# Performance work log

Measured on AMD Instinct MI355X. Metric: run time of the kernel, lower is better.

Reference implementation:

```python
"""Hybrid bidirectional encoder trunk (DEPTH layers), applied with shared weights to two request groups.

Per layer (pre-RMSNorm everywhere, plain residual adds):
  h = x + 1/2 * SwiGLU_1(rms(x))                       (macaron half-step FFN)
  u = rms(h) @ W_in                                    (one combined input projection, columns partitioned)
  mix = concat[ MLA(u_mla) , HGRN2_bidir(u_hgrn) ]     (parallel head groups, 512 + 512 = 1024 wide)
  h = h + mix @ W_o                                    (one output projection)
  h = h + 1/2 * SwiGLU_2(rms(h))                       (macaron half-step FFN)
  h = h + sigmoid(rms(h) @ W_pg) * (p[l] @ W_pp)       (per-layer input embedding)
final RMSNorm.

Inputs:  x_prompt (BATCH, SEQ, D_MODEL), x_sample (DEC_BATCH, DEC_SEQ, D_MODEL),
         p_prompt (DEPTH, BATCH, SEQ, 256), p_sample (DEPTH, DEC_BATCH, DEC_SEQ, 256), weights.
Outputs: (y_prompt (BATCH, SEQ, D_MODEL), y_sample (DEC_BATCH, DEC_SEQ, D_MODEL)).
"""
import math
import jax, jax.numpy as jnp
from jax import lax

D_MODEL = 1024
BATCH = 2
SEQ = 16384
DEPTH = 1
DEC_BATCH = 16
DEC_SEQ = 4096

PLE_DIM = 256
D_FF = 2816
EPS = 1e-6
MLA_HEADS = 8
QK_NOPE = 64
QK_ROPE = 32
V_HEAD = 64
Q_LORA = 384
KV_LORA = 256
MLA_WIDTH = MLA_HEADS * V_HEAD
ROPE_BASE = 10000.0
Q_BLOCK = 128
HG_HEADS = 4
HG_DK = 128
HG_DV = 128
HG_KDIM = HG_HEADS * HG_DK
HG_WIDTH = HG_HEADS * HG_DV
CHUNK = 64
D_MIX = MLA_WIDTH + HG_WIDTH
IN_SIZES = (Q_LORA, KV_LORA, QK_ROPE, HG_KDIM, HG_WIDTH, HG_KDIM, HG_KDIM, HG_WIDTH)
D_IN = Q_LORA + KV_LORA + QK_ROPE + 3 * HG_KDIM + 2 * HG_WIDTH


def _rms(x, g):
    xf = x.astype(jnp.float32)
    y = xf * lax.rsqrt(jnp.mean(xf * xf, axis=-1, keepdims=True) + EPS)
    return y.astype(x.dtype) * g


def _swiglu(x, wg, wu, wd):
    return (jax.nn.silu(x @ wg) * (x @ wu)) @ wd


def _rope(x, cos, sin):
    x1, x2 = jnp.split(x, 2, axis=-1)
    return jnp.concatenate([x1 * cos - x2 * sin, x1 * sin + x2 * cos], axis=-1)


def _split_cols(u):
    out = []
    start = 0
    for n in IN_SIZES:
        out.append(u[..., start:start + n])
        start += n
    return out


def _mla(c_q, c_kv, k_r, q_norm, kv_norm, w_uq, w_uk, w_uv):
    """Bidirectional multi-head latent attention. c_q (B,S,Q_LORA), c_kv (B,S,KV_LORA), k_r (B,S,QK_ROPE)."""
    B, S, _ = c_q.shape
    q = (_rms(c_q, q_norm) @ w_uq).reshape(B, S, MLA_HEADS, QK_NOPE + QK_ROPE)
    q_nope, q_rope = q[..., :QK_NOPE], q[..., QK_NOPE:]
    ckv = _rms(c_kv, kv_norm)
    k_nope = (ckv @ w_uk).reshape(B, S, MLA_HEADS, QK_NOPE)
    v = (ckv @ w_uv).reshape(B, S, MLA_HEADS, V_HEAD)
    inv_freq = jnp.exp(jnp.arange(0, QK_ROPE, 2, dtype=jnp.float32) * (-math.log(ROPE_BASE) / QK_ROPE))
    ang = jnp.arange(S, dtype=jnp.float32)[:, None] * inv_freq[None, :]
    cos = jnp.cos(ang).astype(c_q.dtype)
    sin = jnp.sin(ang).astype(c_q.dtype)
    q_rope = _rope(q_rope, cos[:, None, :], sin[:, None, :])
    k_r = _rope(k_r, cos, sin)
    nb = S // Q_BLOCK
    qn = q_nope.reshape(B, nb, Q_BLOCK, MLA_HEADS, QK_NOPE).transpose(1, 0, 2, 3, 4)
    qr = q_rope.reshape(B, nb, Q_BLOCK, MLA_HEADS, QK_ROPE).transpose(1, 0, 2, 3, 4)
    scale = (QK_NOPE + QK_ROPE) ** -0.5

    def block(args):
        qn_b, qr_b = args
        s = (jnp.einsum('bqhd,bkhd->bhqk', qn_b, k_nope)
             + jnp.einsum('bqhr,bkr->bhqk', qr_b, k_r))
        pr = jax.nn.softmax(s.astype(jnp.float32) * scale, axis=-1).astype(v.dtype)
        return jnp.einsum('bhqk,bkhd->bqhd', pr, v)

    o = lax.map(block, (qn, qr))
    return o.transpose(1, 0, 2, 3, 4).reshape(B, S, MLA_WIDTH)


def _hgrn_chunk_scan(q, k, v, logf):
    """S_t = diag(f_t) S_{t-1} + k_t v_t^T, o_t = S_t^T q_t, chunkwise. q,k,logf (B,H,S,DK); v (B,H,S,DV)."""
    B, H, S, dk = q.shape
    dv = v.shape[-1]
    n = S // CHUNK

    def chunks(t):
        return t.reshape(B, H, n, CHUNK, t.shape[-1]).transpose(2, 0, 1, 3, 4)

    lower = jnp.tril(jnp.ones((CHUNK, CHUNK), dtype=bool))[:, :, None]

    def step(state, inp):
        qc, kc, vc, gc = inp
        b = jnp.cumsum(gc, axis=2)
        o_inter = jnp.einsum('bhtk,bhkv->bhtv', qc * jnp.exp(b), state)
        diff = b[:, :, :, None, :] - b[:, :, None, :, :]
        dec = jnp.exp(jnp.where(lower, diff, -jnp.inf))
        a = jnp.einsum('bhtsk,bhsk->bhts', qc[:, :, :, None, :] * dec, kc)
        o = o_inter + jnp.einsum('bhts,bhsv->bhtv', a, vc)
        b_last = b[:, :, -1:, :]
        state = (jnp.exp(b_last[:, :, 0, :])[..., None] * state
                 + jnp.einsum('bhsk,bhsv->bhkv', kc * jnp.exp(b_last - b), vc))
        return state, o

    state0 = jnp.zeros((B, H, dk, dv), jnp.float32)
    _, o = lax.scan(step, state0, (chunks(q), chunks(k), chunks(v), chunks(logf)))
    return o.transpose(1, 2, 0, 3, 4).reshape(B, H, S, dv)


def _hgrn(h_q, h_i, h_ff, h_fb, h_g, lb_f, lb_b, o_norm):
    """Bidirectional HGRN2 head group; returns (B,S,HG_WIDTH)."""
    B, S, _ = h_q.shape

    def heads(t):
        return t.astype(jnp.float32).reshape(B, S, HG_HEADS, -1).transpose(0, 2, 1, 3)

    q = heads(jax.nn.silu(h_q))
    v = heads(h_i)

    def decay(h_f, lb):
        z = h_f.astype(jnp.float32)
        lb = lb.astype(jnp.float32)
        f = lb + (1.0 - lb) * jax.nn.sigmoid(z)
        return heads((1.0 - lb) * jax.nn.sigmoid(-z)), heads(jnp.log(f))

    k_f, g_f = decay(h_ff, lb_f)
    k_b, g_b = decay(h_fb, lb_b)
    o_fwd = _hgrn_chunk_scan(q, k_f, v, g_f)
    o_bwd = jnp.flip(_hgrn_chunk_scan(jnp.flip(q, axis=2), jnp.flip(k_b, axis=2),
                                      jnp.flip(v, axis=2), jnp.flip(g_b, axis=2)), axis=2)
    o = o_fwd + o_bwd
    o = (o * lax.rsqrt(jnp.mean(o * o, axis=-1, keepdims=True) + EPS)
         * o_norm.astype(jnp.float32).reshape(HG_HEADS, 1, HG_DV))
    o = o.transpose(0, 2, 1, 3).reshape(B, S, HG_WIDTH).astype(h_q.dtype)
    return o * jax.nn.silu(h_g)


def _trunk(x, p, ffn1_norm, ffn1_wg, ffn1_wu, ffn1_wd, mix_norm, w_in, q_norm, w_uq,
           kv_norm, w_uk, w_uv, hg_lb, hg_norm, w_o, ffn2_norm, ffn2_wg, ffn2_wu, ffn2_wd,
           ple_norm, w_ple_gate, w_ple_proj, final_norm):
    lb = jnp.cumsum(jax.nn.softmax(hg_lb.astype(jnp.float32), axis=1), axis=1)
    h = x
    for l in range(DEPTH):
        h = h + 0.5 * _swiglu(_rms(h, ffn1_norm[l]), ffn1_wg[l], ffn1_wu[l], ffn1_wd[l])
        u = _rms(h, mix_norm[l]) @ w_in[l]
        c_q, c_kv, k_r, h_q, h_i, h_ff, h_fb, h_g = _split_cols(u)
        mix = jnp.concatenate([
            _mla(c_q, c_kv, k_r, q_norm[l], kv_norm[l], w_uq[l], w_uk[l], w_uv[l]),
            _hgrn(h_q, h_i, h_ff, h_fb, h_g, lb[0, l], lb[1, l], hg_norm[l]),
        ], axis=-1)
        h = h + mix @ w_o[l]
        h = h + 0.5 * _swiglu(_rms(h, ffn2_norm[l]), ffn2_wg[l], ffn2_wu[l], ffn2_wd[l])
        gate = jax.nn.sigmoid(_rms(h, ple_norm[l]) @ w_ple_gate[l])
        h = h + gate * (p[l].astype(h.dtype) @ w_ple_proj[l])
    return _rms(h, final_norm)


def setup_inputs(seed: int = 0) -> dict:
    key = jax.random.key(seed)
    ks = jax.random.split(key, 32)
    f32 = jnp.float32

    def nrm(k, shape, fan_in):
        return jax.random.normal(k, shape, f32) * (fan_in ** -0.5)

    def gain(k, shape):
        return 1.0 + 0.05 * jax.random.normal(k, shape, f32)

    L = DEPTH
    return {
        "x_prompt": jax.random.normal(ks[0], (BATCH, SEQ, D_MODEL), f32),
        "x_sample": jax.random.normal(ks[1], (DEC_BATCH, DEC_SEQ, D_MODEL), f32),
        "p_prompt": jax.random.normal(ks[2], (DEPTH, BATCH, SEQ, PLE_DIM), f32),
        "p_sample": jax.random.normal(ks[3], (DEPTH, DEC_BATCH, DEC_SEQ, PLE_DIM), f32),
        "ffn1_norm": gain(ks[4], (L, D_MODEL)),
        "ffn1_wg": nrm(ks[5], (L, D_MODEL, D_FF), D_MODEL),
        "ffn1_wu": nrm(ks[6], (L, D_MODEL, D_FF), D_MODEL),
        "ffn1_wd": nrm(ks[7], (L, D_FF, D_MODEL), D_FF),
        "mix_norm": gain(ks[8], (L, D_MODEL)),
        "w_in": nrm(ks[9], (L, D_MODEL, D_IN), D_MODEL),
        "q_norm": gain(ks[10], (L, Q_LORA)),
        "w_uq": nrm(ks[11], (L, Q_LORA, MLA_HEADS * (QK_NOPE + QK_ROPE)), Q_LORA),
        "kv_norm": gain(ks[12], (L, KV_LORA)),
        "w_uk": nrm(ks[13], (L, KV_LORA, MLA_HEADS * QK_NOPE), KV_LORA),
        "w_uv": nrm(ks[14], (L, KV_LORA, MLA_HEADS * V_HEAD), KV_LORA),
        "hg_lb": 0.5 * jax.random.normal(ks[15], (2, L + 1, HG_KDIM), f32),
        "hg_norm": gain(ks[16], (L, HG_WIDTH)),
        "w_o": nrm(ks[17], (L, D_MIX, D_MODEL), D_MIX),
        "ffn2_norm": gain(ks[18], (L, D_MODEL)),
        "ffn2_wg": nrm(ks[19], (L, D_MODEL, D_FF), D_MODEL),
        "ffn2_wu": nrm(ks[20], (L, D_MODEL, D_FF), D_MODEL),
        "ffn2_wd": nrm(ks[21], (L, D_FF, D_MODEL), D_FF),
        "ple_norm": gain(ks[22], (L, D_MODEL)),
        "w_ple_gate": nrm(ks[23], (L, D_MODEL, D_MODEL), D_MODEL),
        "w_ple_proj": nrm(ks[24], (L, PLE_DIM, D_MODEL), PLE_DIM),
        "final_norm": gain(ks[25], (D_MODEL,)),
    }


def reference(x_prompt, x_sample, p_prompt, p_sample, ffn1_norm, ffn1_wg, ffn1_wu, ffn1_wd,
              mix_norm, w_in, q_norm, w_uq, kv_norm, w_uk, w_uv, hg_lb, hg_norm, w_o,
              ffn2_norm, ffn2_wg, ffn2_wu, ffn2_wd, ple_norm, w_ple_gate, w_ple_proj, final_norm):
    w = (ffn1_norm, ffn1_wg, ffn1_wu, ffn1_wd, mix_norm, w_in, q_norm, w_uq, kv_norm, w_uk, w_uv,
         hg_lb, hg_norm, w_o, ffn2_norm, ffn2_wg, ffn2_wu, ffn2_wd, ple_norm, w_ple_gate,
         w_ple_proj, final_norm)
    y_prompt = _trunk(x_prompt, p_prompt, *w)
    y_sample = _trunk(x_sample, p_sample, *w)
    return (y_prompt, y_sample)
```

## Files before the change

kernel.hip:

```cpp
#include <hip/hip_runtime.h>
#include <hip/hip_cooperative_groups.h>
#include <cstdio>
#include <cstdint>
namespace cg = cooperative_groups;

constexpr int DM = 1024, T_P = 32768, T_ALL = 98304, S_P = 16384, S_S = 4096;
constexpr int DFF = 2816, NGU = 5632, NIN = 3328, NMLA = 768, NHG = 2560, PLE = 256;
constexpr float EPS = 1e-6f;
__device__ __forceinline__ int row_pos(int row) { return row < T_P ? (row & (S_P - 1)) : (row & (S_S - 1)); }

namespace pg8 {
#define PG8_LAS __attribute__((address_space(3)))
typedef unsigned short bf16_t;
typedef short bf16x8 __attribute__((ext_vector_type(8)));
typedef float f32x4 __attribute__((ext_vector_type(4)));
typedef unsigned u32x4 __attribute__((ext_vector_type(4)));
constexpr int BM = 256, BK = 64, HALF = 128, HTB = HALF * BK * 2  , STAGE_BYTES = 8 * HTB, NXCD = 8, WGM = 8;

__host__ __device__ __forceinline__ int lds_byte(int r, int c) { const int st = (r >> 4) * 2 + (c >> 5), rr = r & 15, cc = c & 31, ob = rr * 64 + cc * 2; return st * 1024 + (ob ^ (((ob >> 9) & 1) << 5)); }
__host__ __device__ __forceinline__ void stage_rc(int b, int& R, int& C) { const int st = b / 1024, sb = b % 1024, swz = sb ^ (((sb >> 9) & 1) << 5); R = (st >> 1) * 16 + swz / 64; C = (st & 1) * 32 + (swz % 64) / 2; }
__host__ __device__ __forceinline__ int perm32(int rho) { const int n = rho >> 4, i = rho & 15; return 8 * (i >> 2) + 4 * n + (i & 3); }

struct Unit { int pm, pn; };
struct Gemm { const bf16_t* A; const bf16_t* Bt; int M, N, K, lda, ldb; };

struct StaticOrder {
    int nM, nN, nwg, G, c;
    __host__ __device__ void init(int M, int N, int G_, int c_) { nM = M / BM; nN = N / BM; nwg = nM * nN; G = G_; c = c_; }
    __host__ __device__ bool next(int i, Unit& u) const {
        const long L = (long)i * G + c; if (L >= nwg) return false;
        int wgid = (int)L; { const int q = nwg / NXCD, r = nwg % NXCD, xcd = wgid % NXCD, off = wgid / NXCD; wgid = (xcd < r ? xcd * (q + 1) : r * (q + 1) + (xcd - r) * q) + off; }
        const int nig = WGM * nN, gid = wgid / nig, fm = gid * WGM, gsz = (nM - fm) < WGM ? (nM - fm) : WGM;
        u.pm = fm + ((wgid % nig) % gsz); u.pn = (wgid % nig) / gsz; return true;
    }
    __device__ __forceinline__ void a_ready(const Unit&) const {}
    __device__ __forceinline__ void done(const Unit&) const {}
};
__device__ __forceinline__ unsigned cvt_pk_bf16(float lo, float hi) { unsigned r; asm volatile("v_cvt_pk_bf16_f32 %0, %1, %2" : "=v"(r) : "v"(lo), "v"(hi)); return r; }
typedef unsigned u32x2 __attribute__((ext_vector_type(2)));
__device__ __forceinline__ float bf2f(unsigned short h) { return __uint_as_float(((unsigned)h) << 16); }
__device__ __forceinline__ float fsigmoid(float x) { return __builtin_amdgcn_rcpf(1.0f + __expf(-x)); }
__device__ __forceinline__ float row_sum4(float s) { s += __shfl_xor(s, 16); s += __shfl_xor(s, 32); return s; }

struct EpiSwiGLU {
    static constexpr bool PERM = true, AFTER_DRAIN = false;
    bf16_t* O; const float* ss;
    __device__ __forceinline__ void operator()(const f32x4 (&acc)[2][2][4][2], const Unit& u, int wr, int wc, int fr, int fq) const {
        const int row0 = u.pm * BM + wr * 64 + fr; const int col0 = u.pn * HALF + wc * 32 + 8 * fq;
#pragma unroll
        for (int ai = 0; ai < 2; ++ai)
#pragma unroll
            for (int m = 0; m < 4; ++m) { const int row = row0 + ai * HALF + m * 16; const float r = rsqrtf(ss[row] * (1.0f / 1024.0f) + 1e-6f);
                float v[8];
#pragma unroll
                for (int n = 0; n < 2; ++n)
#pragma unroll
                    for (int j = 0; j < 4; ++j) { const float g = acc[ai][0][m][n][j] * r, uu = acc[ai][1][m][n][j] * r; v[n * 4 + j] = g * fsigmoid(g) * uu; }
                u32x4 w; w.x = cvt_pk_bf16(v[0], v[1]); w.y = cvt_pk_bf16(v[2], v[3]); w.z = cvt_pk_bf16(v[4], v[5]); w.w = cvt_pk_bf16(v[6], v[7]);
                *(u32x4*)(O + (size_t)row * 2816 + col0) = w; }
    }
};
template <int MODE> struct EpiRes {
    static constexpr bool PERM = false, AFTER_DRAIN = false;
    const float* xp; const float* xs; float* out; bf16_t* hb; float* ssout; const float* ssin; const bf16_t* proj;
    __device__ __forceinline__ void operator()(const f32x4 (&acc)[2][2][4][2], const Unit& u, int wr, int wc, int fr, int fq) const {
        const int row0 = u.pm * BM + wr * 64 + fr; const int col0 = u.pn * BM + wc * 32 + 4 * fq;
#pragma unroll
        for (int ai = 0; ai < 2; ++ai)
#pragma unroll
            for (int m = 0; m < 4; ++m) { const int row = row0 + ai * HALF + m * 16; float sq = 0.f; float r3 = 0.f;
                if (MODE == 3) r3 = rsqrtf(ssin[row] * (1.0f / 1024.0f) + 1e-6f);
#pragma unroll
                for (int bj = 0; bj < 2; ++bj)
#pragma unroll
                    for (int n = 0; n < 2; ++n) { const int col = col0 + bj * HALF + n * 16; const size_t off = (size_t)row * 1024 + col; f32x4 b, v;
                        if (MODE == 0) { b = (row < 32768) ? *(const f32x4*)(xp + off) : *(const f32x4*)(xs + (off - (size_t)32768 * 1024)); v = b + acc[ai][bj][m][n] * 0.5f; }
                        else if (MODE == 1) { const u32x2 hb2 = *(const u32x2*)(hb + off); b[0] = __uint_as_float(hb2.x << 16); b[1] = __uint_as_float(hb2.x & 0xffff0000u); b[2] = __uint_as_float(hb2.y << 16); b[3] = __uint_as_float(hb2.y & 0xffff0000u); v = b + acc[ai][bj][m][n]; }
                        else if (MODE == 2) { b = *(const f32x4*)(out + off); v = b + acc[ai][bj][m][n] * 0.5f; }
                        else { b = *(const f32x4*)(out + off); const u32x2 p2 = *(const u32x2*)(proj + off); f32x4 pr; pr[0] = __uint_as_float(p2.x << 16); pr[1] = __uint_as_float(p2.x & 0xffff0000u); pr[2] = __uint_as_float(p2.y << 16); pr[3] = __uint_as_float(p2.y & 0xffff0000u);
                            const f32x4 a = acc[ai][bj][m][n] * r3; f32x4 gt; gt[0] = fsigmoid(a[0]); gt[1] = fsigmoid(a[1]); gt[2] = fsigmoid(a[2]); gt[3] = fsigmoid(a[3]); v = b + gt * pr; }
                        sq += (v[0] * v[0] + v[1] * v[1]) + (v[2] * v[2] + v[3] * v[3]);
                        if (MODE != 0) *(f32x4*)(out + off) = v;
                        if (MODE != 3) { u32x2 w; w.x = cvt_pk_bf16(v[0], v[1]); w.y = cvt_pk_bf16(v[2], v[3]); *(u32x2*)(hb + off) = w; } }
                sq = row_sum4(sq);
                if (fq == 0) atomicAdd(ssout + row, sq); }
    }
};
struct EpiWin {
    static constexpr bool PERM = false, AFTER_DRAIN = false;
    bf16_t* umla; bf16_t* uhg; bf16_t* kr; const float* ss1; float* ssq; float* sskv; const float* ropec; const float* ropes;
    __device__ __forceinline__ void operator()(const f32x4 (&acc)[2][2][4][2], const Unit& u, int wr, int wc, int fr, int fq) const {
        const int row0 = u.pm * BM + wr * 64 + fr; const int pn = u.pn;
        bf16_t* dst; int ld, colt;
        if (pn < 3) { dst = umla; ld = 768; colt = pn * BM; } else { dst = uhg; ld = 2560; colt = (pn - 3) * BM; }
        const int col0 = colt + wc * 32 + 4 * fq;
#pragma unroll
        for (int ai = 0; ai < 2; ++ai)
#pragma unroll
            for (int m = 0; m < 4; ++m) { const int row = row0 + ai * HALF + m * 16; const float r = rsqrtf(ss1[row] * (1.0f / 1024.0f) + 1e-6f);
                float sq0 = 0.f, sq1 = 0.f; f32x4 v[2][2];
#pragma unroll
                for (int bj = 0; bj < 2; ++bj)
#pragma unroll
                    for (int n = 0; n < 2; ++n) { v[bj][n] = acc[ai][bj][m][n] * r; const f32x4 x = v[bj][n]; const float s = (x[0] * x[0] + x[1] * x[1]) + (x[2] * x[2] + x[3] * x[3]); if (bj == 0) sq0 += s; else sq1 += s;
                        u32x2 w; w.x = cvt_pk_bf16(x[0], x[1]); w.y = cvt_pk_bf16(x[2], x[3]); *(u32x2*)(dst + (size_t)row * ld + col0 + bj * HALF + n * 16) = w; }
                if (pn < 3) { float s = (pn == 1) ? sq0 : (sq0 + sq1); s = row_sum4(s); if (fq == 0) atomicAdd((pn == 2 ? sskv : ssq) + row, s); }
                if (pn == 1 && wc == 0) {
                    const int pos = row_pos(row); const f32x4 cs = *(const f32x4*)(ropec + pos * 16 + 4 * fq), sn = *(const f32x4*)(ropes + pos * 16 + 4 * fq);
                    const f32x4 x1 = v[1][0], x2 = v[1][1]; const f32x4 o1 = x1 * cs - x2 * sn, o2 = x1 * sn + x2 * cs;
                    u32x2 w1, w2; w1.x = cvt_pk_bf16(o1[0], o1[1]); w1.y = cvt_pk_bf16(o1[2], o1[3]); w2.x = cvt_pk_bf16(o2[0], o2[1]); w2.y = cvt_pk_bf16(o2[2], o2[3]);
                    *(u32x2*)(kr + (size_t)row * 32 + 4 * fq) = w1; *(u32x2*)(kr + (size_t)row * 32 + 16 + 4 * fq) = w2; } }
    }
};
struct EpiBf {
    static constexpr bool PERM = true, AFTER_DRAIN = false;
    bf16_t* O0; bf16_t* O1; int ld; int split; const float* ss; float inv_n; float mul;
    __device__ __forceinline__ void operator()(const f32x4 (&acc)[2][2][4][2], const Unit& u, int wr, int wc, int fr, int fq) const {
        const int row0 = u.pm * BM + wr * 64 + fr; bf16_t* base = O0; int colt = u.pn * BM; if (u.pn >= split) { base = O1; colt = (u.pn - split) * BM; }
        const int col0 = colt + wc * 32 + 8 * fq;
#pragma unroll
        for (int ai = 0; ai < 2; ++ai)
#pragma unroll
            for (int m = 0; m < 4; ++m) { const int row = row0 + ai * HALF + m * 16; const float r = (ss ? rsqrtf(ss[row] * inv_n + 1e-6f) : 1.0f) * mul;
#pragma unroll
                for (int bj = 0; bj < 2; ++bj) { const f32x4 v0 = acc[ai][bj][m][0] * r, v1 = acc[ai][bj][m][1] * r;
                    u32x4 w; w.x = cvt_pk_bf16(v0[0], v0[1]); w.y = cvt_pk_bf16(v0[2], v0[3]); w.z = cvt_pk_bf16(v1[0], v1[1]); w.w = cvt_pk_bf16(v1[2], v1[3]);
                    *(u32x4*)(base + (size_t)row * ld + col0 + bj * HALF) = w; } }
    }
};
template <class Epi, class Sched, bool ALIGN_EPI = false, bool SP2 = false>
__device__ __forceinline__ void gemm_phase(PG8_LAS unsigned char* lds, const Gemm g, const Sched& S, const Epi& E) {
    int tid_ = threadIdx.x; asm volatile("" : "+v"(tid_)); const int tid = tid_, wid = __builtin_amdgcn_readfirstlane(tid >> 6), lane = tid & 63, wr = wid >> 2, wc = wid & 3, fr = lane & 15, fq = lane >> 4;
    const int K = g.K, nt = K / BK;
    unsigned voffA[2], voffB[2];
#pragma unroll
    for (int i = 0; i < 2; ++i) { int R, C; stage_rc(tid * 16 + i * 8192, R, C); const int Rb = Epi::PERM ? ((R & ~31) + perm32(R & 31)) : R;
// ... 367 lines not shown
        const bf16x8 av = *(const bf16x8*)(QH + SWZ256(32 * th + r32, cb)); const bf16x8 bv = *(const bf16x8*)(ST + SWZ256(32 * vb + r32, cb));
        o = __builtin_amdgcn_mfma_f32_32x32x16_bf16(av, bv, o, 0, 0, 0); }
#pragma unroll
      for (int r = 0; r < 16; ++r) { const int t2 = tau0 + ci * 64 + 32 * th + crow(r, hi); const int tok = dir ? (S - 1 - t2) : t2;
        OPd[(size_t)(rowbase + tok) * 512 + h * 128 + 32 * vb + r32] = o[r]; }
      } else { if (tid < 128) dseg *= DD[tid]; }
#pragma unroll
      for (int i = 0; i < 2; ++i) { const int kb = 2 * th + i; const float dk = DD[32 * kb + r32];
#pragma unroll
        for (int r = 0; r < 16; ++r) sacc[i][r] *= dk;
#pragma unroll
        for (int ks = 0; ks < 4; ++ks) { const int cb = (16 * ks + 8 * hi) * 2;
          const bf16x8 av = *(const bf16x8*)(VT + SWZ128(32 * vb + r32, cb)); const bf16x8 bv = *(const bf16x8*)(KT + SWZ128(32 * kb + r32, cb));
          sacc[i] = __builtin_amdgcn_mfma_f32_32x32x16_bf16(av, bv, sacc[i], 0, 0, 0); } }
    }
    __syncthreads();
    if (MODE == 3) { const int th = wid >> 2, vb = wid & 3;
#pragma unroll
      for (int i = 0; i < 2; ++i) { const int kb = 2 * th + i;
#pragma unroll
        for (int r = 0; r < 16; ++r) *(bf16_t*)(ST + SWZ256(32 * vb + crow(r, hi), 2 * (32 * kb + r32))) = (bf16_t)(cvtpk(sacc[i][r], 0.f) & 0xffffu); } }
  }
  if (MODE == 1) {
#pragma unroll
    for (int i = 0; i < 2; ++i)
#pragma unroll
      for (int r = 0; r < 16; ++r) slot_out[(32 * (wid & 3) + crow(r, hi)) * 128 + 32 * (2 * (wid >> 2) + i) + r32] = sacc[i][r];
    if (tid < 128) dseg_out[tid] = dseg;
  }
  __syncthreads();
}
#undef SWZ256
#undef SWZ128
}
typedef unsigned short bf16_t;
typedef float f32x4 __attribute__((ext_vector_type(4)));
typedef unsigned u32x4 __attribute__((ext_vector_type(4)));
typedef unsigned u32x2 __attribute__((ext_vector_type(2)));
typedef short bf16x8 __attribute__((ext_vector_type(8)));
#define LAS __attribute__((address_space(3)))
constexpr size_t MiB = 1u << 20;
constexpr size_t WS_SS = 0;
constexpr size_t WS_ROPEC = 4 * MiB, WS_ROPES = 5 * MiB;
constexpr size_t WS_W1GU = 16 * MiB, WS_W1D = 27 * MiB, WS_WIN = 33 * MiB, WS_WUQ = 40 * MiB, WS_WUKV = 41 * MiB, WS_WO = 42 * MiB, WS_W2GU = 44 * MiB, WS_W2D = 55 * MiB, WS_WPG = 61 * MiB, WS_WPP = 63 * MiB;
constexpr size_t WS_HB = 64 * MiB;
constexpr size_t WS_BIG = 256 * MiB;
constexpr size_t WS_UHG = WS_BIG, WS_UMLA = WS_BIG + 480 * MiB, WS_MIX = WS_BIG + 480 * MiB, WS_ACT = WS_BIG, WS_PROJ = WS_BIG;
constexpr size_t WS_PB = 928 * MiB;
constexpr size_t WS_SLOT = 976 * MiB;
constexpr size_t WS_DSEG = 8 * MiB;
constexpr size_t WS_END = 1024 * MiB;
constexpr size_t DO_Q = 0, DO_KN = 144 * MiB, DO_V = 240 * MiB, DO_KR = 336 * MiB;
constexpr int LDS_BYTES = 147456;

struct Params {
  const float* in[26];
  float* out; unsigned char* ws;
};

__device__ __forceinline__ unsigned f2bf(float f) { unsigned u = __builtin_bit_cast(unsigned, f); return (u + 0x7fffu + ((u >> 16) & 1u)) >> 16; }
__device__ __forceinline__ unsigned pk2(float lo, float hi) { return f2bf(lo) | (f2bf(hi) << 16); }
__device__ __forceinline__ float wave_sum(float v) {
#pragma unroll
  for (int o = 1; o < 64; o <<= 1) v += __shfl_xor(v, o);
  return v;
}
__device__ __forceinline__ void prep_item(const float* W, int ld, int col0, const float* fold, bf16_t* WT, int K, int n0, int k0, float* scr, int lane) {
#pragma unroll 8
  for (int i = 0; i < 32; ++i) { const int kk = 2 * i + (lane >> 5); float v = 0.f; if (W) { v = W[(size_t)(k0 + kk) * ld + col0 + (lane & 31)]; if (fold) v *= fold[k0 + kk]; } scr[kk * 33 + (lane & 31)] = v; }
  asm volatile("s_waitcnt lgkmcnt(0)" ::: "memory");
  const int c = lane & 7;
#pragma unroll
  for (int j = 0; j < 4; ++j) { const int n = (lane >> 3) + 8 * j; const float* s = scr + (8 * c) * 33 + n;
    u32x4 o; o.x = pk2(s[0 * 33], s[1 * 33]); o.y = pk2(s[2 * 33], s[3 * 33]); o.z = pk2(s[4 * 33], s[5 * 33]); o.w = pk2(s[6 * 33], s[7 * 33]);
    *(u32x4*)(WT + (size_t)(n0 + n) * K + k0 + 8 * c) = o; }
  asm volatile("s_waitcnt lgkmcnt(0)" ::: "memory");
}
__device__ __forceinline__ void sincos_d(double x, float& s, float& c) {
  const double TWO_PI = 6.283185307179586476925286766559, INV_2PI = 0.15915494309189533576888376337251;
  double k = __builtin_rint(x * INV_2PI); double r = x - k * TWO_PI;
  const double HALF_PI = 1.5707963267948966192313216916398;
  double q = __builtin_rint(r * 0.63661977236758134308); double y = r - q * HALF_PI; int qi = ((int)q) & 3;
  double y2 = y * y;
  double sp = y * (1.0 + y2 * (-1.0 / 6 + y2 * (1.0 / 120 + y2 * (-1.0 / 5040 + y2 * (1.0 / 362880 + y2 * (-1.0 / 39916800 + y2 * (1.0 / 6227020800.0)))))));
  double cp = 1.0 + y2 * (-0.5 + y2 * (1.0 / 24 + y2 * (-1.0 / 720 + y2 * (1.0 / 40320 + y2 * (-1.0 / 3628800 + y2 * (1.0 / 479001600.0 + y2 * (-1.0 / 87178291200.0)))))));
  double ss, cc;
  if (qi == 0) { ss = sp; cc = cp; } else if (qi == 1) { ss = cp; cc = -sp; } else if (qi == 2) { ss = -sp; cc = -cp; } else { ss = -cp; cc = sp; }
  s = (float)ss; c = (float)cc;
}

__device__ __forceinline__ void p0_prologue(const Params& P, unsigned char* ws, char* lds) {
  int tid_ = threadIdx.x; asm volatile("" : "+v"(tid_)); const int tid = tid_, lane = tid & 63, wave = tid >> 6;
  const int gw = blockIdx.x * 8 + wave, NGW = gridDim.x * 8;
  float* scr = (float*)(lds + wave * 16384);
  constexpr int NJ = 10;
  const int jN[NJ] = {NGU, 1024, NIN, 768, 1024, 1024, NGU, 1024, 1024, 1024};
  const int jK[NJ] = {1024, DFF, 1024, 384, 256, 1024, 1024, DFF, 1024, 256};
  int total = 0;
#pragma unroll
  for (int j = 0; j < NJ; ++j) total += (jN[j] / 32) * (jK[j] / 64);
  for (int it = gw; it < total; it += NGW) {
    int r = it, job = 0;
#pragma unroll
    for (int j = 0; j < NJ; ++j) { const int cnt = (jN[j] / 32) * (jK[j] / 64); if (job == j && r >= cnt) { r -= cnt; job = j + 1; } }
    int N = 0, K = 0;
#pragma unroll
// ... 7 lines not shown
      if (n0 < 384) col0 = n0; else if (n0 < 416) col0 = 640 + (n0 - 384); else if (n0 < 512) W = nullptr; else if (n0 < 768) col0 = 384 + (n0 - 512); else col0 = 672 + (n0 - 768); }
    else if (job == 3) { W = P.in[11]; ld = 768; col0 = n0; fold = P.in[10]; WT = (bf16_t*)(ws + WS_WUQ); }
    else if (job == 4) { if (n0 < 512) { W = P.in[13]; col0 = n0; } else { W = P.in[14]; col0 = n0 - 512; } ld = 512; fold = P.in[12]; WT = (bf16_t*)(ws + WS_WUKV); }
    else if (job == 5) { W = P.in[17]; ld = 1024; col0 = n0; WT = (bf16_t*)(ws + WS_WO); }
    else if (job == 8) { W = P.in[23]; ld = 1024; col0 = n0; fold = P.in[22]; WT = (bf16_t*)(ws + WS_WPG); }
    else { W = P.in[24]; ld = 1024; col0 = n0; WT = (bf16_t*)(ws + WS_WPP); }
    prep_item(W, ld, col0, fold, WT, K, n0, k0, scr, lane);
  }
  float* ss = (float*)(ws + WS_SS); bf16_t* HB = (bf16_t*)(ws + WS_HB); bf16_t* PB = (bf16_t*)(ws + WS_PB);
  for (int m = gw; m < T_ALL; m += NGW) {
    const float* xr = (m < T_P) ? P.in[0] + (size_t)m * DM : P.in[1] + (size_t)(m - T_P) * DM;
    const f32x4* x4 = (const f32x4*)xr + lane; float s = 0.f; f32x4 v[4];
#pragma unroll
    for (int j = 0; j < 4; ++j) { v[j] = x4[64 * j]; s += (v[j][0] * v[j][0] + v[j][1] * v[j][1]) + (v[j][2] * v[j][2] + v[j][3] * v[j][3]); }
    s = wave_sum(s);
    u32x2* o8 = (u32x2*)(HB + (size_t)m * DM) + lane;
#pragma unroll
    for (int j = 0; j < 4; ++j) { u32x2 w; w.x = pk2(v[j][0], v[j][1]); w.y = pk2(v[j][2], v[j][3]); o8[64 * j] = w; }
    const float* pr = (m < T_P) ? P.in[2] + (size_t)m * PLE : P.in[3] + (size_t)(m - T_P) * PLE;
    const f32x4 pv = ((const f32x4*)pr)[lane]; u32x2 w; w.x = pk2(pv[0], pv[1]); w.y = pk2(pv[2], pv[3]); ((u32x2*)(PB + (size_t)m * PLE))[lane] = w;
    if (lane < 7) ss[(size_t)lane * T_ALL + m] = (lane == 0) ? s : 0.f;
  }
  float* rc = (float*)(ws + WS_ROPEC); float* rs = (float*)(ws + WS_ROPES);
  for (int e = blockIdx.x * 512 + tid; e < S_P * 16; e += gridDim.x * 512) {
    const int pos = e >> 4, i = e & 15;
    const float cst = (float)(-9.210340371976184 / 32.0); const float arg = (float)(2 * i) * cst;
    const double a = (double)arg; const double nn = __builtin_rint(a * 1.4426950408889634); const double rr = a - nn * 0.69314718055994530942;
    double ex = 1.0 + rr * (1.0 + rr * (0.5 + rr * (1.0 / 6 + rr * (1.0 / 24 + rr * (1.0 / 120 + rr * (1.0 / 720 + rr * (1.0 / 5040 + rr * (1.0 / 40320 + rr * (1.0 / 362880 + rr * (1.0 / 3628800 + rr * (1.0 / 39916800)))))))))));
    ex = ex * __builtin_ldexp(1.0, (int)nn);
    const float invf = (float)ex; const float ang = (float)pos * invf;
    float sv, cv; sincos_d((double)ang, sv, cv); rc[e] = cv; rs[e] = sv;
  }
}
__device__ __forceinline__ void hg_combine(const float* OP, const bf16_t* U, const float* hg_norm, bf16_t* MIX) {
  int tid_ = threadIdx.x; asm volatile("" : "+v"(tid_)); const int lane = tid_ & 63, wave = tid_ >> 6; const int gw = blockIdx.x * 8 + wave, NGW = gridDim.x * 8;
  f32x4 gn0 = *(const f32x4*)(hg_norm + 8 * lane), gn1 = *(const f32x4*)(hg_norm + 8 * lane + 4);
  for (int m = gw; m < T_ALL; m += NGW) {
    const float* a = OP + (size_t)m * 512 + 8 * lane; const float* b = a + (size_t)T_ALL * 512;
    f32x4 o0 = *(const f32x4*)a + *(const f32x4*)b, o1 = *(const f32x4*)(a + 4) + *(const f32x4*)(b + 4);
    float s = (o0[0] * o0[0] + o0[1] * o0[1]) + (o0[2] * o0[2] + o0[3] * o0[3]) + (o1[0] * o1[0] + o1[1] * o1[1]) + (o1[2] * o1[2] + o1[3] * o1[3]);
    s += __shfl_xor(s, 1); s += __shfl_xor(s, 2); s += __shfl_xor(s, 4); s += __shfl_xor(s, 8);
    const float r = rsqrtf(s * (1.0f / 128.0f) + EPS);
    const bf16x8 g = *(const bf16x8*)(U + (size_t)m * 2560 + 2048 + 8 * lane);
    float ov[8] = {o0[0], o0[1], o0[2], o0[3], o1[0], o1[1], o1[2], o1[3]}; float gnv[8] = {gn0[0], gn0[1], gn0[2], gn0[3], gn1[0], gn1[1], gn1[2], gn1[3]};
    unsigned w[4];
#pragma unroll
    for (int j = 0; j < 8; j += 2) { float r2[2];
#pragma unroll
      for (int e = 0; e < 2; ++e) { const float x = __uint_as_float(((unsigned)(unsigned short)g[j + e]) << 16); const float sl = x * __builtin_amdgcn_rcpf(1.0f + __expf(-x)); r2[e] = ov[j + e] * r * gnv[j + e] * sl; }
      w[j >> 1] = pk2(r2[0], r2[1]); }
    *(u32x4*)(MIX + (size_t)m * 1024 + 512 + 8 * lane) = (u32x4){w[0], w[1], w[2], w[3]};
  }
}
__device__ __forceinline__ void final_norm(float* out, const float* ss4, const float* fn) {
  int tid_ = threadIdx.x; asm volatile("" : "+v"(tid_)); const int lane = tid_ & 63, wave = tid_ >> 6; const int gw = blockIdx.x * 8 + wave, NGW = gridDim.x * 8;
  f32x4 g[4];
#pragma unroll
  for (int j = 0; j < 4; ++j) g[j] = ((const f32x4*)fn)[lane + 64 * j];
  for (int m = gw; m < T_ALL; m += NGW) {
    const float r = rsqrtf(ss4[m] * (1.0f / 1024.0f) + EPS);
    f32x4* p = (f32x4*)(out + (size_t)m * DM) + lane;
#pragma unroll
    for (int j = 0; j < 4; ++j) { const f32x4 v = p[64 * j]; p[64 * j] = v * r * g[j]; }
  }
}

#define GSYNC() cg::this_grid().sync()

template <class Epi> __device__ __forceinline__ void run_gemm(LAS unsigned char* lds, const bf16_t* A, int lda, const bf16_t* Bt, int ldb, int N, int K, const Epi& E) {
  pg8::Gemm g{A, Bt, T_ALL, N, K, lda, ldb}; pg8::StaticOrder S; S.init(T_ALL, N, (int)gridDim.x, (int)blockIdx.x);
  pg8::gemm_phase<Epi, pg8::StaticOrder, true, true>(lds, g, S, E);
}

__global__ void __launch_bounds__(512, 2) mk_fwd(Params P) {
  extern __shared__ __attribute__((aligned(16))) unsigned char lds[];
  unsigned char* ws = P.ws; float* out = P.out; unsigned char* dob = (unsigned char*)P.out;
  LAS unsigned char* l3 = (LAS unsigned char*)lds;
  float* ss = (float*)(ws + WS_SS);
  float* ss0 = ss, *ss1 = ss + T_ALL, *ss2 = ss + 2 * (size_t)T_ALL, *ss3 = ss + 3 * (size_t)T_ALL, *ss4 = ss + 4 * (size_t)T_ALL, *ssq = ss + 5 * (size_t)T_ALL, *sskv = ss + 6 * (size_t)T_ALL;
  const float* ropec = (const float*)(ws + WS_ROPEC); const float* ropes = (const float*)(ws + WS_ROPES);
  bf16_t* HB = (bf16_t*)(ws + WS_HB); bf16_t* ACT = (bf16_t*)(ws + WS_ACT); bf16_t* UHG = (bf16_t*)(ws + WS_UHG); bf16_t* UMLA = (bf16_t*)(ws + WS_UMLA);
  bf16_t* MIX = (bf16_t*)(ws + WS_MIX); bf16_t* PROJ = (bf16_t*)(ws + WS_PROJ); bf16_t* PB = (bf16_t*)(ws + WS_PB);
  bf16_t* Qb = (bf16_t*)(dob + DO_Q); bf16_t* KN = (bf16_t*)(dob + DO_KN); bf16_t* Vb = (bf16_t*)(dob + DO_V); bf16_t* KR = (bf16_t*)(dob + DO_KR);

  p0_prologue(P, ws, (char*)lds);
  GSYNC();
  { pg8::EpiSwiGLU E{ACT, ss0}; run_gemm(l3, HB, 1024, (const bf16_t*)(ws + WS_W1GU), 1024, NGU, 1024, E); }
  GSYNC();
  { pg8::EpiRes<0> E{P.in[0], P.in[1], out, HB, ss1, nullptr, nullptr}; run_gemm(l3, ACT, DFF, (const bf16_t*)(ws + WS_W1D), DFF, 1024, DFF, E); }
  GSYNC();
  { pg8::EpiWin E{UMLA, UHG, KR, ss1, ssq, sskv, ropec, ropes}; run_gemm(l3, HB, 1024, (const bf16_t*)(ws + WS_WIN), 1024, NIN, 1024, E); }
  GSYNC();
  { pg8::EpiBf E{Qb, Qb, 768, 1000, ssq, 1.0f / 384.0f, att::SCALE * 1.4426950408889634f}; run_gemm(l3, UMLA, 768, (const bf16_t*)(ws + WS_WUQ), 384, 768, 384, E); }
  { pg8::EpiBf E{KN, Vb, 512, 2, sskv, 1.0f / 256.0f, 1.0f}; run_gemm(l3, UMLA + 512, 768, (const bf16_t*)(ws + WS_WUKV), 256, 1024, 256, E); }
  GSYNC();
  {
    const int G = gridDim.x, bx = blockIdx.x;
    if (G == 256) {
      const int xcd = bx & 7, idx = bx >> 3;
      for (int i = 0; i < 12; ++i) {
        int rowbase, seq, h, qb;
        if (i < 4) { const int pair = 2 * xcd + (i >> 1); const int b = pair >> 3; h = pair & 7; qb = idx * 2 + (i & 1); rowbase = b * S_P; seq = S_P; }
        else { const int j = i - 4; const int pair = 16 * xcd + 2 * j + (idx >> 4); const int b = pair >> 3; h = pair & 7; qb = idx & 15; rowbase = T_P + b * S_S; seq = S_S; }
        att::attn_unit(Qb + (size_t)(rowbase + qb * 256) * 768 + h * 96, KN + (size_t)rowbase * 512 + h * 64, KR + (size_t)rowbase * 32, Vb + (size_t)rowbase * 512 + h * 64,
                       MIX + (size_t)(rowbase + qb * 256) * 1024 + h * 64, seq, rowbase + qb * 256, ropec, ropes, (char*)lds);
      }
    } else {
      for (int u = bx; u < 3072; u += G) {
        int rowbase, seq, h, qb;
        if (u < 1024) { const int pair = u >> 6; const int b = pair >> 3; h = pair & 7; qb = u & 63; rowbase = b * S_P; seq = S_P; }
        else { const int v = u - 1024; const int pair = v >> 4; const int b = pair >> 3; h = pair & 7; qb = v & 15; rowbase = T_P + b * S_S; seq = S_S; }
        att::attn_unit(Qb + (size_t)(rowbase + qb * 256) * 768 + h * 96, KN + (size_t)rowbase * 512 + h * 64, KR + (size_t)rowbase * 32, Vb + (size_t)rowbase * 512 + h * 64,
                       MIX + (size_t)(rowbase + qb * 256) * 1024 + h * 64, seq, rowbase + qb * 256, ropec, ropes, (char*)lds);
      }
    }
  }
  GSYNC();
  {
    float* SLOT = (float*)(ws + WS_SLOT); float* DSEG = (float*)(ws + WS_DSEG);
    for (int u = blockIdx.x; u < 768; u += gridDim.x) {
      int chainid, seg, nseg;
      if (u < 256) { chainid = u >> 4; seg = u & 15; nseg = 16; } else { const int u2 = u - 256; chainid = 16 + (u2 >> 2); seg = u2 & 3; nseg = 4; }
      if (seg == nseg - 1) continue;
      int rowbase, S, h, dir;
      if (chainid < 16) { const int b = chainid >> 3; h = (chainid >> 1) & 3; dir = chainid & 1; rowbase = b * S_P; S = S_P; }
      else { const int c2 = chainid - 16; const int b = c2 >> 3; h = (c2 >> 1) & 3; dir = c2 & 1; rowbase = T_P + b * S_S; S = S_S; }
      hg::chain<1>(UHG, out, P.in[15], rowbase, S, h, dir, seg * 1024, 16, nullptr, SLOT + (size_t)u * 16384, DSEG + (size_t)u * 128, (char*)lds);
    }
  }
  GSYNC();
  {
    float* SLOT = (float*)(ws + WS_SLOT); const float* DSEG = (const float*)(ws + WS_DSEG);
    int tid_ = threadIdx.x; asm volatile("" : "+v"(tid_));
    for (int e = blockIdx.x * 512 + tid_; e < 144 * 16384; e += gridDim.x * 512) {
      const int chainid = e >> 14, el = e & 16383, k = el & 127;
      int u0, nseg; if (chainid < 16) { u0 = chainid * 16; nseg = 16; } else { u0 = 256 + (chainid - 16) * 4; nseg = 4; }
      float Sv = 0.f;
      for (int s = 1; s < nseg; ++s) { float* sl = SLOT + (size_t)(u0 + s - 1) * 16384 + el; Sv = DSEG[(size_t)(u0 + s - 1) * 128 + k] * Sv + *sl; *sl = Sv; }
    }
  }
  GSYNC();
  {
    const float* SLOT = (const float*)(ws + WS_SLOT);
    for (int u = blockIdx.x; u < 768; u += gridDim.x) {
      int chainid, seg;
      if (u < 256) { chainid = u >> 4; seg = u & 15; } else { const int u2 = u - 256; chainid = 16 + (u2 >> 2); seg = u2 & 3; }
      int rowbase, S, h, dir;
      if (chainid < 16) { const int b = chainid >> 3; h = (chainid >> 1) & 3; dir = chainid & 1; rowbase = b * S_P; S = S_P; }
      else { const int c2 = chainid - 16; const int b = c2 >> 3; h = (c2 >> 1) & 3; dir = c2 & 1; rowbase = T_P + b * S_S; S = S_S; }
      hg::chain<3>(UHG, out, P.in[15], rowbase, S, h, dir, seg * 1024, 16, seg ? SLOT + (size_t)(u - 1) * 16384 : nullptr, nullptr, nullptr, (char*)lds);
    }
  }
  GSYNC();
  hg_combine(out, UHG, P.in[16], MIX);
  GSYNC();
  { pg8::EpiRes<1> E{nullptr, nullptr, out, HB, ss2, nullptr, nullptr}; run_gemm(l3, MIX, 1024, (const bf16_t*)(ws + WS_WO), 1024, 1024, 1024, E); }
  GSYNC();
  { pg8::EpiSwiGLU E{ACT, ss2}; run_gemm(l3, HB, 1024, (const bf16_t*)(ws + WS_W2GU), 1024, NGU, 1024, E); }
  GSYNC();
  { pg8::EpiRes<2> E{nullptr, nullptr, out, HB, ss3, nullptr, nullptr}; run_gemm(l3, ACT, DFF, (const bf16_t*)(ws + WS_W2D), DFF, 1024, DFF, E); }
  GSYNC();
  { pg8::EpiBf E{PROJ, PROJ, 1024, 1000, nullptr, 0.f, 1.0f}; run_gemm(l3, PB, 256, (const bf16_t*)(ws + WS_WPP), 256, 1024, 256, E); }
  GSYNC();
  { pg8::EpiRes<3> E{nullptr, nullptr, out, HB, ss4, ss3, PROJ}; run_gemm(l3, HB, 1024, (const bf16_t*)(ws + WS_WPG), 1024, 1024, 1024, E); }
  GSYNC();
  final_norm(out, ss4, P.in[25]);
}

extern "C" void kernel_launch(void* const* d_in, const int* in_sizes, int n_in, void* d_out, int out_size, void* d_ws, size_t ws_size, hipStream_t stream) {
  static int grid = 0;
  if (grid == 0) {
    if (n_in != 26 || out_size != T_ALL * DM || ws_size < WS_END) { fprintf(stderr, "kernel_launch: unexpected shapes n_in %d out %d ws %zu\n", n_in, out_size, ws_size); grid = -1; return; }
    int dev = 0, cus = 0, per_cu = 0;
    if (hipGetDevice(&dev) != hipSuccess || hipDeviceGetAttribute(&cus, hipDeviceAttributeMultiprocessorCount, dev) != hipSuccess) { grid = -1; return; }
    if (hipFuncSetAttribute((const void*)mk_fwd, hipFuncAttributeMaxDynamicSharedMemorySize, LDS_BYTES) != hipSuccess) { fprintf(stderr, "kernel_launch: LDS attribute failed\n"); grid = -1; return; }
    if (hipOccupancyMaxActiveBlocksPerMultiprocessor(&per_cu, (const void*)mk_fwd, 512, LDS_BYTES) != hipSuccess || per_cu < 1) { fprintf(stderr, "kernel_launch: occupancy query says %d\n", per_cu); per_cu = 1; }
    (void)hipGetLastError();
    grid = cus;
  }
  if (grid < 0) return;
  Params p{};
  for (int i = 0; i < 26; ++i) p.in[i] = (const float*)d_in[i];
  p.out = (float*)d_out; p.ws = (unsigned char*)d_ws;
  void* args[] = {&p};
  hipError_t e = hipLaunchCooperativeKernel((void*)mk_fwd, dim3(grid), dim3(512), args, LDS_BYTES, stream);
  if (e != hipSuccess) fprintf(stderr, "cooperative launch failed: %s (grid %d)\n", hipGetErrorString(e), grid);
}
```

Measured before the change: 8.731 ms.

## Keep residual stream in bf16 only and replace grid sync with hierarchical XCD barrier

The residual epilogues stop reading and writing an fp32 copy of the hidden state in the output buffer. They now read the bf16 HB copy and write bf16 with 8-wide vector accesses, and the final norm reads a bf16 snapshot. This removes large fp32 residual traffic, at the cost of extra bf16 rounding of the residual stream at each step. Separately, the cooperative-groups grid sync is replaced by a custom two-level barrier (per-XCD counters, then a top-level counter) with spin timeouts, meant to cut grid-wide synchronization cost.

```diff
diff --git a/kernel.hip b/kernel.hip
--- a/kernel.hip
+++ b/kernel.hip
@@ -61,27 +61,34 @@
     }
 };
 template <int MODE> struct EpiRes {
-    static constexpr bool PERM = false, AFTER_DRAIN = false;
-    const float* xp; const float* xs; float* out; bf16_t* hb; float* ssout; const float* ssin; const bf16_t* proj;
+    static constexpr bool PERM = true, AFTER_DRAIN = false;
+    const float* xp; const float* xs; bf16_t* hb; bf16_t* hout; float* ssout; const float* ssin; const bf16_t* proj;
     __device__ __forceinline__ void operator()(const f32x4 (&acc)[2][2][4][2], const Unit& u, int wr, int wc, int fr, int fq) const {
-        const int row0 = u.pm * BM + wr * 64 + fr; const int col0 = u.pn * BM + wc * 32 + 4 * fq;
+        const int row0 = u.pm * BM + wr * 64 + fr; const int col0 = u.pn * BM + wc * 32 + 8 * fq;
 #pragma unroll
         for (int ai = 0; ai < 2; ++ai)
 #pragma unroll
             for (int m = 0; m < 4; ++m) { const int row = row0 + ai * HALF + m * 16; float sq = 0.f; float r3 = 0.f;
                 if (MODE == 3) r3 = rsqrtf(ssin[row] * (1.0f / 1024.0f) + 1e-6f);
 #pragma unroll
-                for (int bj = 0; bj < 2; ++bj)
-#pragma unroll
-                    for (int n = 0; n < 2; ++n) { const int col = col0 + bj * HALF + n * 16; const size_t off = (size_t)row * 1024 + col; f32x4 b, v;
-                        if (MODE == 0) { b = (row < 32768) ? *(const f32x4*)(xp + off) : *(const f32x4*)(xs + (off - (size_t)32768 * 1024)); v = b + acc[ai][bj][m][n] * 0.5f; }
-                        else if (MODE == 1) { const u32x2 hb2 = *(const u32x2*)(hb + off); b[0] = __uint_as_float(hb2.x << 16); b[1] = __uint_as_float(hb2.x & 0xffff0000u); b[2] = __uint_as_float(hb2.y << 16); b[3] = __uint_as_float(hb2.y & 0xffff0000u); v = b + acc[ai][bj][m][n]; }
-                        else if (MODE == 2) { b = *(const f32x4*)(out + off); v = b + acc[ai][bj][m][n] * 0.5f; }
-                        else { b = *(const f32x4*)(out + off); const u32x2 p2 = *(const u32x2*)(proj + off); f32x4 pr; pr[0] = __uint_as_float(p2.x << 16); pr[1] = __uint_as_float(p2.x & 0xffff0000u); pr[2] = __uint_as_float(p2.y << 16); pr[3] = __uint_as_float(p2.y & 0xffff0000u);
-                            const f32x4 a = acc[ai][bj][m][n] * r3; f32x4 gt; gt[0] = fsigmoid(a[0]); gt[1] = fsigmoid(a[1]); gt[2] = fsigmoid(a[2]); gt[3] = fsigmoid(a[3]); v = b + gt * pr; }
-                        sq += (v[0] * v[0] + v[1] * v[1]) + (v[2] * v[2] + v[3] * v[3]);
-                        if (MODE != 0) *(f32x4*)(out + off) = v;
-                        if (MODE != 3) { u32x2 w; w.x = cvt_pk_bf16(v[0], v[1]); w.y = cvt_pk_bf16(v[2], v[3]); *(u32x2*)(hb + off) = w; } }
+                for (int bj = 0; bj < 2; ++bj) { const size_t off = (size_t)row * 1024 + col0 + bj * HALF; float b[8], v[8];
+                    if (MODE == 0) { const float* xr = (row < 32768) ? (xp + off) : (xs + (off - (size_t)32768 * 1024)); const f32x4 b0 = *(const f32x4*)xr, b1 = *(const f32x4*)(xr + 4);
+                        b[0] = b0[0]; b[1] = b0[1]; b[2] = b0[2]; b[3] = b0[3]; b[4] = b1[0]; b[5] = b1[1]; b[6] = b1[2]; b[7] = b1[3]; }
+                    else { const u32x4 h4 = *(const u32x4*)(hb + off);
+                        b[0] = __uint_as_float(h4.x << 16); b[1] = __uint_as_float(h4.x & 0xffff0000u); b[2] = __uint_as_float(h4.y << 16); b[3] = __uint_as_float(h4.y & 0xffff0000u);
+                        b[4] = __uint_as_float(h4.z << 16); b[5] = __uint_as_float(h4.z & 0xffff0000u); b[6] = __uint_as_float(h4.w << 16); b[7] = __uint_as_float(h4.w & 0xffff0000u); }
+                    if (MODE == 3) { const u32x4 p4 = *(const u32x4*)(proj + off); float pr[8];
+                        pr[0] = __uint_as_float(p4.x << 16); pr[1] = __uint_as_float(p4.x & 0xffff0000u); pr[2] = __uint_as_float(p4.y << 16); pr[3] = __uint_as_float(p4.y & 0xffff0000u);
+                        pr[4] = __uint_as_float(p4.z << 16); pr[5] = __uint_as_float(p4.z & 0xffff0000u); pr[6] = __uint_as_float(p4.w << 16); pr[7] = __uint_as_float(p4.w & 0xffff0000u);
+#pragma unroll
+                        for (int j = 0; j < 8; ++j) v[j] = b[j] + fsigmoid(acc[ai][bj][m][j >> 2][j & 3] * r3) * pr[j]; }
+                    else {
+#pragma unroll
+                        for (int j = 0; j < 8; ++j) v[j] = b[j] + acc[ai][bj][m][j >> 2][j & 3] * ((MODE == 1) ? 1.0f : 0.5f); }
+#pragma unroll
+                    for (int j = 0; j < 8; ++j) sq += v[j] * v[j];
+                    u32x4 w; w.x = cvt_pk_bf16(v[0], v[1]); w.y = cvt_pk_bf16(v[2], v[3]); w.z = cvt_pk_bf16(v[4], v[5]); w.w = cvt_pk_bf16(v[6], v[7]);
+                    *(u32x4*)(((MODE == 3) ? hout : hb) + off) = w; }
                 sq = row_sum4(sq);
                 if (fq == 0) atomicAdd(ssout + row, sq); }
     }
@@ -555,6 +562,76 @@
 constexpr size_t WS_END = 1024 * MiB;
 constexpr size_t DO_Q = 0, DO_KN = 144 * MiB, DO_V = 240 * MiB, DO_KR = 336 * MiB;
 constexpr int LDS_BYTES = 147456;
+constexpr int LDS_BARST = 147392;
+constexpr size_t WS_BAR = 12 * MiB;
+#define XB_TMO      128
+#define XB_XCNT(j)  (256  + 64 * (j))
+#define XB_XSUB(j)  (1280 + 64 * (j))
+#define XB_XGEN(j)  (2304 + 64 * (j))
+#define XB_TOP      3328
+#define XB_TOPGEN   3392
+#define XCD_BAR_WORDS 3456
+#define XB_SPIN_CAP (1u << 18)
+
+__device__ __forceinline__ unsigned xb_ld(unsigned* p)              { return __hip_atomic_load(p, __ATOMIC_RELAXED, __HIP_MEMORY_SCOPE_AGENT); }
+__device__ __forceinline__ unsigned xb_add(unsigned* p, unsigned v) { return __hip_atomic_fetch_add(p, v, __ATOMIC_RELAXED, __HIP_MEMORY_SCOPE_AGENT); }
+__device__ __forceinline__ unsigned xb_xcc_id() { return (unsigned)__builtin_amdgcn_s_getreg((3 << 11) | 20) & 0xFu; }
+#define XB_SPIN(cond, bar) do { unsigned _sp = 0; while (cond) { __builtin_amdgcn_s_sleep(1); \
+    if ((++_sp & 255u) == 0u) { if (xb_ld(&(bar)[XB_TMO])) break; if (_sp > XB_SPIN_CAP) { atomicAdd(&(bar)[XB_TMO], 1u); break; } } } } while (0)
+
+struct XcdBarrier {
+    unsigned* bar; unsigned x;
+    volatile LAS unsigned* st;
+};
+
+__device__ __forceinline__ XcdBarrier xcd_barrier_post(unsigned* bar, volatile LAS unsigned* st) {
+    XcdBarrier b; b.bar = bar; b.x = xb_xcc_id(); b.st = st;
+    if (threadIdx.x == 0) (void)xb_add(&bar[XB_XCNT(b.x)], 1u);
+    return b;
+}
+__device__ __forceinline__ void xcd_barrier_complete(unsigned* bar, unsigned x, unsigned& nloc, unsigned& nx) {
+    const unsigned G = gridDim.x * gridDim.y * gridDim.z;
+    unsigned sum, cnt, mine, sp = 0u;
+    for (;;) {
+        sum = 0u; cnt = 0u; mine = 0u;
+#pragma unroll
+        for (unsigned j = 0; j < 16; ++j) { const unsigned c = xb_ld(&bar[XB_XCNT(j)]); sum += c; cnt += (c > 0u) ? 1u : 0u; mine = (j == x) ? c : mine; }
+        if (sum == G) break;
+        __builtin_amdgcn_s_sleep(1);
+        if ((++sp & 255u) == 0u) { if (xb_ld(&bar[XB_TMO])) break; if (sp > XB_SPIN_CAP) { atomicAdd(&bar[XB_TMO], 1u); break; } }
+    }
+    nloc = mine > 0u ? mine : 1u; nx = cnt > 0u ? cnt : 1u;
+}
+
+__device__ __forceinline__ void xcd_barrier(const XcdBarrier& b) {
+    asm volatile("s_waitcnt vmcnt(0)" ::: "memory");
+    __syncthreads();
+    if (threadIdx.x == 0) {
+        unsigned* bar = b.bar;
+        __builtin_amdgcn_s_waitcnt(0);
+        unsigned nloc = b.st[0], nx = b.st[1];
+        if (nloc == 0u) { xcd_barrier_complete(bar, b.x, nloc, nx); b.st[0] = nloc; b.st[1] = nx; }
+        const unsigned old = xb_add(&bar[XB_XSUB(b.x)], 1u);
+        const unsigned gen = old / nloc;
+        if (old + 1u == (gen + 1u) * nloc) {
+            __builtin_amdgcn_fence(__ATOMIC_RELEASE, "agent");
+            asm volatile("s_waitcnt vmcnt(0)" ::: "memory");
+            const unsigned og = xb_add(&bar[XB_TOP], 1u);
+            const unsigned tg = og / nx;
+            if (og + 1u == (tg + 1u) * nx) xb_add(&bar[XB_TOPGEN], 1u);
+            else XB_SPIN(xb_ld(&bar[XB_TOPGEN]) == tg, bar);
+            __builtin_amdgcn_fence(__ATOMIC_ACQUIRE, "agent");
+            xb_add(&bar[XB_XGEN(b.x)], 1u);
+            asm volatile("s_waitcnt vmcnt(0)" ::: "memory");
+        } else {
+            XB_SPIN(xb_ld(&bar[XB_XGEN(b.x)]) == gen, bar);
+            __builtin_amdgcn_fence(__ATOMIC_ACQUIRE, "agent");
+            asm volatile("s_waitcnt vmcnt(0)" ::: "memory");
+        }
+    }
+    __syncthreads();
+}
+
 
 struct Params {
   const float* in[26];
@@ -668,20 +745,22 @@
     *(u32x4*)(MIX + (size_t)m * 1024 + 512 + 8 * lane) = (u32x4){w[0], w[1], w[2], w[3]};
   }
 }
-__device__ __forceinline__ void final_norm(float* out, const float* ss4, const float* fn) {
+__device__ __forceinline__ void final_norm(float* out, const bf16_t* h4, const float* ss4, const float* fn) {
   int tid_ = threadIdx.x; asm volatile("" : "+v"(tid_)); const int lane = tid_ & 63, wave = tid_ >> 6; const int gw = blockIdx.x * 8 + wave, NGW = gridDim.x * 8;
-  f32x4 g[4];
-#pragma unroll
-  for (int j = 0; j < 4; ++j) g[j] = ((const f32x4*)fn)[lane + 64 * j];
+  f32x4 g[2][2];
+#pragma unroll
+  for (int j = 0; j < 2; ++j) { g[j][0] = *(const f32x4*)(fn + 512 * j + 8 * lane); g[j][1] = *(const f32x4*)(fn + 512 * j + 8 * lane + 4); }
   for (int m = gw; m < T_ALL; m += NGW) {
     const float r = rsqrtf(ss4[m] * (1.0f / 1024.0f) + EPS);
-    f32x4* p = (f32x4*)(out + (size_t)m * DM) + lane;
-#pragma unroll
-    for (int j = 0; j < 4; ++j) { const f32x4 v = p[64 * j]; p[64 * j] = v * r * g[j]; }
-  }
-}
-
-#define GSYNC() cg::this_grid().sync()
+#pragma unroll
+    for (int j = 0; j < 2; ++j) { const u32x4 h = *(const u32x4*)(h4 + (size_t)m * DM + 512 * j + 8 * lane);
+      f32x4 a, b; a[0] = __uint_as_float(h.x << 16); a[1] = __uint_as_float(h.x & 0xffff0000u); a[2] = __uint_as_float(h.y << 16); a[3] = __uint_as_float(h.y & 0xffff0000u);
+      b[0] = __uint_as_float(h.z << 16); b[1] = __uint_as_float(h.z & 0xffff0000u); b[2] = __uint_as_float(h.w << 16); b[3] = __uint_as_float(h.w & 0xffff0000u);
+      float* o = out + (size_t)m * DM + 512 * j + 8 * lane; *(f32x4*)o = a * r * g[j][0]; *(f32x4*)(o + 4) = b * r * g[j][1]; }
+  }
+}
+
+#define GSYNC() xcd_barrier(xbar)
 
 template <class Epi> __device__ __forceinline__ void run_gemm(LAS unsigned char* lds, const bf16_t* A, int lda, const bf16_t* Bt, int ldb, int N, int K, const Epi& E) {
   pg8::Gemm g{A, Bt, T_ALL, N, K, lda, ldb}; pg8::StaticOrder S; S.init(T_ALL, N, (int)gridDim.x, (int)blockIdx.x);
@@ -696,14 +775,17 @@
   float* ss0 = ss, *ss1 = ss + T_ALL, *ss2 = ss + 2 * (size_t)T_ALL, *ss3 = ss + 3 * (size_t)T_ALL, *ss4 = ss + 4 * (size_t)T_ALL, *ssq = ss + 5 * (size_t)T_ALL, *sskv = ss + 6 * (size_t)T_ALL;
   const float* ropec = (const float*)(ws + WS_ROPEC); const float* ropes = (const float*)(ws + WS_ROPES);
   bf16_t* HB = (bf16_t*)(ws + WS_HB); bf16_t* ACT = (bf16_t*)(ws + WS_ACT); bf16_t* UHG = (bf16_t*)(ws + WS_UHG); bf16_t* UMLA = (bf16_t*)(ws + WS_UMLA);
-  bf16_t* MIX = (bf16_t*)(ws + WS_MIX); bf16_t* PROJ = (bf16_t*)(ws + WS_PROJ); bf16_t* PB = (bf16_t*)(ws + WS_PB);
+  bf16_t* MIX = (bf16_t*)(ws + WS_MIX); bf16_t* H4B = (bf16_t*)(ws + WS_MIX);     bf16_t* PROJ = (bf16_t*)(ws + WS_PROJ); bf16_t* PB = (bf16_t*)(ws + WS_PB);
   bf16_t* Qb = (bf16_t*)(dob + DO_Q); bf16_t* KN = (bf16_t*)(dob + DO_KN); bf16_t* Vb = (bf16_t*)(dob + DO_V); bf16_t* KR = (bf16_t*)(dob + DO_KR);
 
+  if (threadIdx.x < 16) ((LAS unsigned*)(l3 + LDS_BARST))[threadIdx.x] = 0u;
+  if (blockIdx.x == 0) { for (int i = threadIdx.x; i < XCD_BAR_WORDS; i += 512) __hip_atomic_store((unsigned*)(ws + WS_BAR) + i, 0u, __ATOMIC_RELAXED, __HIP_MEMORY_SCOPE_AGENT); }
   p0_prologue(P, ws, (char*)lds);
-  GSYNC();
+  cg::this_grid().sync();
+  const XcdBarrier xbar = xcd_barrier_post((unsigned*)(ws + WS_BAR), (volatile LAS unsigned*)(l3 + LDS_BARST));
   { pg8::EpiSwiGLU E{ACT, ss0}; run_gemm(l3, HB, 1024, (const bf16_t*)(ws + WS_W1GU), 1024, NGU, 1024, E); }
   GSYNC();
-  { pg8::EpiRes<0> E{P.in[0], P.in[1], out, HB, ss1, nullptr, nullptr}; run_gemm(l3, ACT, DFF, (const bf16_t*)(ws + WS_W1D), DFF, 1024, DFF, E); }
+  { pg8::EpiRes<0> E{P.in[0], P.in[1], HB, nullptr, ss1, nullptr, nullptr}; run_gemm(l3, ACT, DFF, (const bf16_t*)(ws + WS_W1D), DFF, 1024, DFF, E); }
   GSYNC();
   { pg8::EpiWin E{UMLA, UHG, KR, ss1, ssq, sskv, ropec, ropes}; run_gemm(l3, HB, 1024, (const bf16_t*)(ws + WS_WIN), 1024, NIN, 1024, E); }
   GSYNC();
@@ -770,17 +852,17 @@
   GSYNC();
   hg_combine(out, UHG, P.in[16], MIX);
   GSYNC();
-  { pg8::EpiRes<1> E{nullptr, nullptr, out, HB, ss2, nullptr, nullptr}; run_gemm(l3, MIX, 1024, (const bf16_t*)(ws + WS_WO), 1024, 1024, 1024, E); }
+  { pg8::EpiRes<1> E{nullptr, nullptr, HB, nullptr, ss2, nullptr, nullptr}; run_gemm(l3, MIX, 1024, (const bf16_t*)(ws + WS_WO), 1024, 1024, 1024, E); }
   GSYNC();
   { pg8::EpiSwiGLU E{ACT, ss2}; run_gemm(l3, HB, 1024, (const bf16_t*)(ws + WS_W2GU), 1024, NGU, 1024, E); }
   GSYNC();
-  { pg8::EpiRes<2> E{nullptr, nullptr, out, HB, ss3, nullptr, nullptr}; run_gemm(l3, ACT, DFF, (const bf16_t*)(ws + WS_W2D), DFF, 1024, DFF, E); }
+  { pg8::EpiRes<2> E{nullptr, nullptr, HB, nullptr, ss3, nullptr, nullptr}; run_gemm(l3, ACT, DFF, (const bf16_t*)(ws + WS_W2D), DFF, 1024, DFF, E); }
   GSYNC();
   { pg8::EpiBf E{PROJ, PROJ, 1024, 1000, nullptr, 0.f, 1.0f}; run_gemm(l3, PB, 256, (const bf16_t*)(ws + WS_WPP), 256, 1024, 256, E); }
   GSYNC();
-  { pg8::EpiRes<3> E{nullptr, nullptr, out, HB, ss4, ss3, PROJ}; run_gemm(l3, HB, 1024, (const bf16_t*)(ws + WS_WPG), 1024, 1024, 1024, E); }
-  GSYNC();
-  final_norm(out, ss4, P.in[25]);
+  { pg8::EpiRes<3> E{nullptr, nullptr, HB, H4B, ss4, ss3, PROJ}; run_gemm(l3, HB, 1024, (const bf16_t*)(ws + WS_WPG), 1024, 1024, 1024, E); }
+  GSYNC();
+  final_norm(out, H4B, ss4, P.in[25]);
 }
 
 extern "C" void kernel_launch(void* const* d_in, const int* in_sizes, int n_in, void* d_out, int out_size, void* d_ws, size_t ws_size, hipStream_t stream) {
```

Measured after the change: 8.183 ms. 6.3% less time.
